# Kernel optimization log

Measured on AMD Instinct MI355X. Metric: run time of the kernel, lower is better.

Reference implementation:

```python
"""Hybrid autoregressive decoder trunk: 4 residual layers, all mixers causal.

Even layers: pre-RMSNorm -> one combined input projection whose columns are split
between token mixer A (chunked causal gMLP spatial gating, 8 channel groups) and
token mixer B (LongNet-style mixture of dilated sliding-window attentions, 8 heads,
QK-norm, NoPE) -> concat -> one output projection -> residual.
Odd layers: pre-RMSNorm -> token mixer C (chunked gated linear attention, GLA) ->
residual.
Every layer: pre-RMSNorm -> gated MLP with causal depthwise conv (width 3) on the
gate branch -> residual.

Input  x: (BATCH, SEQ, D_MODEL) float32 plus per-layer parameters.
Output   : (BATCH, SEQ, D_MODEL).
"""
import jax, jax.numpy as jnp
from jax import lax

D_MODEL = 1024
BATCH = 4
SEQ = 4096
DEPTH = 4

A_GROUPS = 8
A_GROUP_DIM = 64
A_WIDTH = A_GROUPS * A_GROUP_DIM
A_CHUNK = 128
B_HEADS = 8
B_HEAD_DIM = 64
B_WIDTH = B_HEADS * B_HEAD_DIM
B_BRANCHES = ((128, 1), (512, 4), (2048, 16))
B_BLOCK = 128
C_HEADS = 4
C_DK = 128
C_DV = 256
C_GATE_RANK = 16
C_TAU = 16.0
C_CHUNK = 64
D_FF = 2816
CONV_W = 3

EPS = 1e-6
NEG = -1e30
N_EVEN = (DEPTH + 1) // 2
N_ODD = DEPTH // 2
EVEN_IN = 2 * A_WIDTH + 3 * B_WIDTH
ODD_IN = 2 * C_HEADS * C_DK + 2 * C_HEADS * C_DV + C_GATE_RANK


def rms_norm(x, g):
    xf = x.astype(jnp.float32)
    return xf * lax.rsqrt(jnp.mean(xf * xf, -1, keepdims=True) + EPS) * g.astype(jnp.float32)


def layer_norm(x, g, b):
    xf = x.astype(jnp.float32)
    mu = jnp.mean(xf, -1, keepdims=True)
    xc = xf - mu
    return xc * lax.rsqrt(jnp.mean(xc * xc, -1, keepdims=True) + EPS) * g + b


def causal_dwconv(h, w, b):
    S = h.shape[1]
    hp = jnp.pad(h, ((0, 0), (CONV_W - 1, 0), (0, 0)))
    out = b
    for k in range(CONV_W):
        out = out + hp[:, k:k + S] * w[k]
    return out


def chunked_gmlp(u, v, ln_g, ln_b, w_s, b_s):
    Bn, S, _ = u.shape
    nc = S // A_CHUNK
    vn = layer_norm(v, ln_g, ln_b).reshape(Bn, nc, A_CHUNK, A_GROUPS, A_GROUP_DIM)
    causal = jnp.tril(jnp.ones((A_CHUNK, A_CHUNK), dtype=bool))
    ws = jnp.where(causal[None], w_s.astype(jnp.float32), 0.0)
    mixed = jnp.einsum('gts,bnsgc->bntgc', ws, vn) + b_s.astype(jnp.float32).T[:, :, None]
    return u.astype(jnp.float32) * mixed.reshape(Bn, S, A_WIDTH)


def dilated_branch(q, k, v, window, dilation):
    """q, k, v: (B, H, S, hd) float32. Query t attends to t, t-d, ..., t-window.
    Keys are gathered by stride: positions m*d + r form residue subsequences, on
    which the pattern is a causal band of width window//d, evaluated in 128-blocks
    (current + previous block). Returns normalised output and log-denominator."""
    Bn, H, S, hd = q.shape
    span = dilation * B_BLOCK
    Sp = -(-S // span) * span
    M = Sp // dilation
    nb = M // B_BLOCK
    n_back = window // dilation

    def to_blocks(t):
        t = jnp.pad(t, ((0, 0), (0, 0), (0, Sp - S), (0, 0)))
        t = t.reshape(Bn, H, M, dilation, hd)
        t = jnp.moveaxis(t, 3, 2)
        return t.reshape(Bn, H, dilation, nb, B_BLOCK, hd)

    def band(t):
        tp = jnp.pad(t, ((0, 0), (0, 0), (0, 0), (1, 0), (0, 0), (0, 0)))
        return jnp.concatenate([tp[:, :, :, :-1], tp[:, :, :, 1:]], axis=4)

    qb = to_blocks(q)
    kk = band(to_blocks(k))
    vv = band(to_blocks(v))

    i = jnp.arange(B_BLOCK)[:, None]
    j = jnp.arange(2 * B_BLOCK)[None, :]
    dist = B_BLOCK + i - j
    in_band = (dist >= 0) & (dist <= n_back)
    valid = in_band[None] & ((jnp.arange(nb) > 0)[:, None, None] | (j >= B_BLOCK)[None])

    s = jnp.einsum('bhrnic,bhrnjc->bhrnij', qb, kk) * (hd ** -0.5)
    s = jnp.where(valid, s, NEG)
    m = jnp.max(s, -1, keepdims=True)
    p = jnp.exp(s - m)
    den = jnp.sum(p, -1)
    o = jnp.einsum('bhrnij,bhrnjc->bhrnic', p, vv) / den[..., None]
    lse = m[..., 0] + jnp.log(den)

    def from_blocks(t):
        tail = t.shape[5:]
        t = t.reshape((Bn, H, dilation, M) + tail)
        t = jnp.moveaxis(t, 2, 3).reshape((Bn, H, Sp) + tail)
        return t[:, :, :S]

    return from_blocks(o), from_blocks(lse)


def even_mixer(h, w_in, a_ln_g, a_ln_b, a_ws, a_bs, q_g, k_g, w_out):
    Bn, S, _ = h.shape
    z = h @ w_in
    u, v, q, k, vb = jnp.split(
        z, [A_WIDTH, 2 * A_WIDTH, 2 * A_WIDTH + B_WIDTH, 2 * A_WIDTH + 2 * B_WIDTH], axis=-1)
    a_out = chunked_gmlp(jax.nn.gelu(u, approximate=False), jax.nn.gelu(v, approximate=False),
                         a_ln_g, a_ln_b, a_ws, a_bs)

    def heads(t):
        return t.reshape(Bn, S, B_HEADS, B_HEAD_DIM).transpose(0, 2, 1, 3)

    qh = rms_norm(heads(q), q_g)
    kh = rms_norm(heads(k), k_g)
    vh = heads(vb).astype(jnp.float32)
    outs, lses = [], []
    for window, dilation in B_BRANCHES:
        o_r, l_r = dilated_branch(qh, kh, vh, window, dilation)
        outs.append(o_r)
        lses.append(l_r)
    wts = jax.nn.softmax(jnp.stack(lses), axis=0)
    o = jnp.einsum('rbhs,rbhsc->bhsc', wts, jnp.stack(outs))
    b_out = o.transpose(0, 2, 1, 3).reshape(Bn, S, B_WIDTH)
    return jnp.concatenate([a_out, b_out], axis=-1).astype(h.dtype) @ w_out


def gla_chunked(q, k, v, log_a):
    Bn, H, S, dk = q.shape
    dv = v.shape[-1]
    nc = S // C_CHUNK

    def rs(t):
        return t.reshape(Bn, H, nc, C_CHUNK, t.shape[-1])

    q, k, v, log_a = rs(q), rs(k), rs(v), rs(log_a)
    b = jnp.cumsum(log_a, axis=3)
    b_last = b[:, :, :, -1:]
    q_t = q * jnp.exp(b)
    k_t = k * jnp.exp(-b)
    k_s = k * jnp.exp(b_last - b)
    causal = jnp.tril(jnp.ones((C_CHUNK, C_CHUNK), dtype=bool))
    attn = jnp.where(causal, jnp.einsum('bhnik,bhnjk->bhnij', q_t, k_t), 0.0)
    o_intra = jnp.einsum('bhnij,bhnjv->bhniv', attn, v)
    kv = jnp.einsum('bhnjk,bhnjv->bhnkv', k_s, v)
    decay = jnp.exp(b_last[:, :, :, 0])

    def step(state, inp):
        kv_n, d_n = inp
        return d_n[..., None] * state + kv_n, state

    init = jnp.zeros((Bn, H, dk, dv), jnp.float32)
    _, states = lax.scan(step, init, (jnp.moveaxis(kv, 2, 0), jnp.moveaxis(decay, 2, 0)))
    states = jnp.moveaxis(states, 0, 2)
    o_inter = jnp.einsum('bhnik,bhnkv->bhniv', q_t, states)
    return (o_intra + o_inter).reshape(Bn, H, S, dv)


def gla_mixer(h, w_in, w_a2, b_a, head_g, w_out):
    Bn, S, _ = h.shape
    hk, hv = C_HEADS * C_DK, C_HEADS * C_DV
    z = h @ w_in
    q, k, v, r, ga = jnp.split(z, [hk, 2 * hk, 2 * hk + hv, 2 * hk + 2 * hv], axis=-1)

    def heads(t, dh):
        return t.reshape(Bn, S, C_HEADS, dh).transpose(0, 2, 1, 3).astype(jnp.float32)

    log_a = jax.nn.log_sigmoid((ga @ w_a2 + b_a).astype(jnp.float32)) / C_TAU
    o = gla_chunked(heads(q, C_DK) * (C_DK ** -0.5), heads(k, C_DK), heads(v, C_DV),
                    heads(log_a, C_DK))
    o = rms_norm(o, head_g)
    o = o.transpose(0, 2, 1, 3).reshape(Bn, S, hv) * jax.nn.silu(r.astype(jnp.float32))
    return o.astype(h.dtype) @ w_out


def conv_ffn(h, w_gate, w_up, conv_w, conv_b, w_down):
    g = causal_dwconv(h @ w_gate, conv_w, conv_b)
    return (jax.nn.silu(g) * (h @ w_up)) @ w_down


def setup_inputs(seed: int = 0) -> dict:
    key = jax.random.key(seed)
    ks = iter(jax.random.split(key, 32))

    def nrm(shape, scale):
        return jax.random.normal(next(ks), shape, jnp.float32) * scale

    res = (2 * DEPTH) ** -0.5
    return {
        "x": nrm((BATCH, SEQ, D_MODEL), 1.0),
        "norm_mix_g": 1.0 + nrm((DEPTH, D_MODEL), 0.1),
        "norm_ffn_g": 1.0 + nrm((DEPTH, D_MODEL), 0.1),
        "ev_w_in": nrm((N_EVEN, D_MODEL, EVEN_IN), D_MODEL ** -0.5),
        "ev_a_ln_g": 1.0 + nrm((N_EVEN, A_WIDTH), 0.1),
        "ev_a_ln_b": nrm((N_EVEN, A_WIDTH), 0.02),
        "ev_a_ws": nrm((N_EVEN, A_GROUPS, A_CHUNK, A_CHUNK), A_CHUNK ** -0.5),
        "ev_a_bs": 1.0 + nrm((N_EVEN, A_GROUPS, A_CHUNK), 0.1),
        "ev_q_g": 1.0 + nrm((N_EVEN, B_HEAD_DIM), 0.1),
        "ev_k_g": 1.0 + nrm((N_EVEN, B_HEAD_DIM), 0.1),
        "ev_w_out": nrm((N_EVEN, A_WIDTH + B_WIDTH, D_MODEL), (A_WIDTH + B_WIDTH) ** -0.5 * res),
        "od_w_in": nrm((N_ODD, D_MODEL, ODD_IN), D_MODEL ** -0.5),
        "od_w_a2": nrm((N_ODD, C_GATE_RANK, C_HEADS * C_DK), C_GATE_RANK ** -0.5),
        "od_b_a": nrm((N_ODD, C_HEADS * C_DK), 0.5),
        "od_head_g": 1.0 + nrm((N_ODD, C_DV), 0.1),
        "od_w_out": nrm((N_ODD, C_HEADS * C_DV, D_MODEL), (C_HEADS * C_DV) ** -0.5 * res),
        "ffn_w_gate": nrm((DEPTH, D_MODEL, D_FF), D_MODEL ** -0.5),
        "ffn_w_up": nrm((DEPTH, D_MODEL, D_FF), D_MODEL ** -0.5),
        "ffn_conv_w": nrm((DEPTH, CONV_W, D_FF), CONV_W ** -0.5),
        "ffn_conv_b": nrm((DEPTH, D_FF), 0.02),
        "ffn_w_down": nrm((DEPTH, D_FF, D_MODEL), D_FF ** -0.5 * res),
    }


def reference(x, norm_mix_g, norm_ffn_g,
              ev_w_in, ev_a_ln_g, ev_a_ln_b, ev_a_ws, ev_a_bs, ev_q_g, ev_k_g, ev_w_out,
              od_w_in, od_w_a2, od_b_a, od_head_g, od_w_out,
              ffn_w_gate, ffn_w_up, ffn_conv_w, ffn_conv_b, ffn_w_down):
    for layer in range(DEPTH):
        h = rms_norm(x, norm_mix_g[layer]).astype(x.dtype)
        if layer % 2 == 0:
            e = layer // 2
            mix = even_mixer(h, ev_w_in[e], ev_a_ln_g[e], ev_a_ln_b[e], ev_a_ws[e], ev_a_bs[e],
                             ev_q_g[e], ev_k_g[e], ev_w_out[e])
        else:
            o = layer // 2
            mix = gla_mixer(h, od_w_in[o], od_w_a2[o], od_b_a[o], od_head_g[o], od_w_out[o])
        x = x + mix.astype(x.dtype)
        h = rms_norm(x, norm_ffn_g[layer]).astype(x.dtype)
        x = x + conv_ffn(h, ffn_w_gate[layer], ffn_w_up[layer], ffn_conv_w[layer],
                         ffn_conv_b[layer], ffn_w_down[layer]).astype(x.dtype)
    return x
```

## Files before the change

kernel.hip:

```cpp
#include <hip/hip_runtime.h>
#include <cstdio>
#include <cstdint>

#define LAS __attribute__((address_space(3)))
#define GAS __attribute__((address_space(1)))
typedef unsigned short bf16_t;
typedef short bf16x8 __attribute__((ext_vector_type(8)));
typedef float f32x4 __attribute__((ext_vector_type(4)));
typedef float f32x2 __attribute__((ext_vector_type(2)));
typedef unsigned u32x4 __attribute__((ext_vector_type(4)));
typedef unsigned u32x2 __attribute__((ext_vector_type(2)));

constexpr int D = 1024, BATCH = 4, SEQ = 4096, M = BATCH * SEQ, DEPTH = 4;
constexpr int EV_N = 2560, OD_N = 3072, OD_NSRC = 3088, FF = 2816, GU_N = 2 * FF;
constexpr float EPS = 1e-6f;

constexpr size_t MiB = 1u << 20;
constexpr size_t WS_CTL = 0, CTL_ZERO_BYTES = 1 * MiB;
constexpr size_t WS_RSQ = 1 * MiB;
constexpr size_t WS_LNP = 2 * MiB;
constexpr size_t WS_GA = 3 * MiB;
constexpr size_t WS_HALO = 4 * MiB;
constexpr size_t WS_FIXP = 6 * MiB;
constexpr size_t WS_FIXU = 8 * MiB;
constexpr size_t WS_SMALLW = 10 * MiB;
constexpr size_t WS_WMIX = 12 * MiB;
constexpr size_t OFF_EVIN = 0, OFF_EVOUT = 10 * MiB, OFF_ODIN = 14 * MiB, OFF_ODOUT = 26 * MiB;
constexpr size_t WS_WFFN = 42 * MiB;
constexpr size_t OFF_WDOWN = 11 * MiB;
constexpr size_t WS_XB = 60 * MiB;
constexpr size_t WS_Z = 92 * MiB;
constexpr size_t WS_AUX = 188 * MiB;
constexpr size_t WS_END = 252 * MiB;
constexpr int CW_BAR = 4096;

constexpr int NWAVES = 8;
__device__ __forceinline__ unsigned f2bf(float f) { unsigned u = __builtin_bit_cast(unsigned, f); return (u + 0x7fffu + ((u >> 16) & 1u)) >> 16; }
__device__ __forceinline__ unsigned pk2(float lo, float hi) { return f2bf(lo) | (f2bf(hi) << 16); }
__device__ __forceinline__ float bf2f(unsigned short h) { return __builtin_bit_cast(float, (unsigned)h << 16); }
typedef __bf16 bf2_t __attribute__((ext_vector_type(2)));
__device__ __forceinline__ unsigned cvt_pk_bf16(float lo, float hi) { const bf2_t r = __builtin_convertvector((f32x2){lo, hi}, bf2_t); return __builtin_bit_cast(unsigned, r); }
__device__ __forceinline__ float silu_f(float x) { return x * __builtin_amdgcn_rcpf(1.0f + __expf(-x)); }
__device__ __forceinline__ f32x2 gelu_pk(f32x2 v) {
    const f32x2 av = __builtin_elementwise_abs(v), d = av * 0.2316418882f + 1.0f;
    f32x2 t; t.x = __builtin_amdgcn_rcpf(d.x); t.y = __builtin_amdgcn_rcpf(d.y);
    f32x2 q = t * 0.5307027145f + (-0.7265760135f); q = q * t + 0.7107068705f; q = q * t + (-0.142248368f); q = q * t + 0.127414796f; q = q * t;
    const f32x2 s = (v * v) * (-0.72134752044f);
    f32x2 e; e.x = __builtin_amdgcn_exp2f(s.x); e.y = __builtin_amdgcn_exp2f(s.y);
    const f32x2 m = v * (q * e), r = v - m;
    f32x2 o; o.x = v.x < 0.f ? m.x : r.x; o.y = v.y < 0.f ? m.y : r.y; return o;
}
__device__ __forceinline__ f32x4 gelu4(f32x4 v) { f32x2 a = gelu_pk((f32x2){v[0], v[1]}), b = gelu_pk((f32x2){v[2], v[3]}); return (f32x4){a.x, a.y, b.x, b.y}; }
__device__ __forceinline__ float sum4(f32x4 v) { return (v[0] + v[1]) + (v[2] + v[3]); }
__device__ __forceinline__ float dot4(f32x4 v) { return (v[0] * v[0] + v[1] * v[1]) + (v[2] * v[2] + v[3] * v[3]); }
__device__ __forceinline__ u32x4 pack8(f32x4 a, f32x4 b) { u32x4 w; w.x = cvt_pk_bf16(a[0], a[1]); w.y = cvt_pk_bf16(a[2], a[3]); w.z = cvt_pk_bf16(b[0], b[1]); w.w = cvt_pk_bf16(b[2], b[3]); return w; }

namespace pg8 {
constexpr int BM = 256, BK = 64, HALF = 128, HTB = HALF * BK * 2, STAGE_BYTES = 8 * HTB, NXCD = 8, WGM = 8;
__host__ __device__ __forceinline__ int lds_byte(int r, int c) { const int st = (r >> 4) * 2 + (c >> 5), rr = r & 15, cc = c & 31, ob = rr * 64 + cc * 2; return st * 1024 + (ob ^ (((ob >> 9) & 1) << 5)); }
__host__ __device__ __forceinline__ void stage_rc(int b, int& R, int& C) { const int st = b / 1024, sb = b % 1024, swz = sb ^ (((sb >> 9) & 1) << 5); R = (st >> 1) * 16 + swz / 64; C = (st & 1) * 32 + (swz % 64) / 2; }
__host__ __device__ __forceinline__ int perm32(int rho) { const int n = rho >> 4, i = rho & 15; return 8 * (i >> 2) + 4 * n + (i & 3); }
struct Unit { int pm, pn; };
struct Gemm { const bf16_t* A; const bf16_t* Bt; int M, N, K, lda; };
struct StaticOrder {
    int nM, nN, nwg, G, c;
    __device__ void init(int M_, int N_, int G_, int c_) { nM = M_ / BM; nN = N_ / BM; nwg = nM * nN; G = G_; c = c_; }
    __device__ bool next(int i, Unit& u) const {
        const long L = (long)i * G + c; if (L >= nwg) return false;
        int wgid = (int)L; { const int q = nwg / NXCD, r = nwg % NXCD, xcd = wgid % NXCD, off = wgid / NXCD; wgid = (xcd < r ? xcd * (q + 1) : r * (q + 1) + (xcd - r) * q) + off; }
        const int nig = WGM * nN, gid = wgid / nig, fm = gid * WGM, gsz = (nM - fm) < WGM ? (nM - fm) : WGM;
        u.pm = fm + ((wgid % nig) % gsz); u.pn = (wgid % nig) / gsz; return true;
    }
};
template <class Epi>
__device__ __forceinline__ void gemm_phase(LAS unsigned char* lds, const Gemm g, const StaticOrder& S, const Epi& E, const int tid) {
    const int wid = __builtin_amdgcn_readfirstlane(tid >> 6), lane = tid & 63, wr = wid >> 2, wc = wid & 3, fr = lane & 15, fq = lane >> 4;
    const int K = g.K, nt = K / BK, lda = g.lda;
    unsigned voffA[2], voffB[2];
#pragma unroll
    for (int i = 0; i < 2; ++i) { int R, C; stage_rc(tid * 16 + i * 8192, R, C); const int Rb = (R & ~31) + perm32(R & 31);
        voffA[i] = (unsigned)(R * lda + C) * 2u; voffB[i] = (unsigned)(Rb * K + C) * 2u; }
    const size_t kstep = (size_t)(BK * 2);
    const size_t hstepA = (size_t)HALF * lda * 2, hstepB = (size_t)HALF * K * 2;
    const size_t tstepA = 2 * hstepA, tstepB = 2 * hstepB;
    const unsigned ldsw = (unsigned)wid * 1024u;
    const int aoff = lds_byte(wr * 64 + fr, fq * 8), boff = lds_byte(wc * 32 + fr, fq * 8);
// ... 62 lines not shown
    PG8_BAR;
#undef PG8_SA
#undef PG8_SB
#undef PG8_STAGE
#undef PG8_LDA
#undef PG8_LDB
#undef PG8_MMA
#undef PG8_WAIT_V
#undef PG8_WAIT_L
#undef PG8_BAR
#undef PG8_SCHED
}
}
using pg8::Unit;

__device__ __forceinline__ void row_rstd(const GAS float* rsq, int rowb, int fq, float (&rs)[2][4]) {
#pragma unroll
    for (int ai = 0; ai < 2; ++ai)
#pragma unroll
        for (int m = 0; m < 4; ++m) {
            const int row = rowb + ai * 128 + m * 16;
            const f32x4 p = *(const GAS f32x4*)(rsq + (size_t)row * 16 + 4 * fq);
            float s = sum4(p); s += __shfl_xor(s, 16); s += __shfl_xor(s, 32);
            rs[ai][m] = rsqrtf(s * (1.0f / 1024.0f) + EPS);
        }
}

struct EpiEvenIn {
    GAS bf16_t* Z; const GAS float* rsq; GAS float* lnp; const GAS float* qg; const GAS float* kg;
    __device__ __forceinline__ void operator()(const f32x4 (&acc)[2][2][4][2], const Unit& u, int wr, int wc, int fr, int fq) const {
        asm volatile("" : "+v"(fr), "+v"(fq));
        const int rowb = u.pm * 256 + wr * 64 + fr, kind = u.pn >> 1;
        float rs[2][4]; row_rstd(rsq, rowb, fq, rs);
        if (kind == 1 || kind == 3) {
            const GAS float* g = (kind == 1) ? qg : kg; const float sc = (kind == 1) ? 0.125f : 1.0f;
            f32x4 gv[2][2];
#pragma unroll
            for (int bj = 0; bj < 2; ++bj)
#pragma unroll
                for (int n = 0; n < 2; ++n) gv[bj][n] = *(const GAS f32x4*)(g + 32 * bj + 8 * fq + 4 * n) * sc;
#pragma unroll
            for (int ai = 0; ai < 2; ++ai)
#pragma unroll
                for (int m = 0; m < 4; ++m) {
                    float ss = 0.f;
#pragma unroll
                    for (int bj = 0; bj < 2; ++bj)
#pragma unroll
                        for (int n = 0; n < 2; ++n) ss += dot4(acc[ai][bj][m][n]);
                    ss += __shfl_xor(ss, 16); ss += __shfl_xor(ss, 32);
                    const float r = rs[ai][m], rh = rsqrtf(ss * r * r * (1.0f / 64.0f) + EPS) * r;
                    GAS bf16_t* rowp = Z + (size_t)(rowb + ai * 128 + m * 16) * EV_N + u.pn * 256 + 64 * wc + 8 * fq;
#pragma unroll
                    for (int bj = 0; bj < 2; ++bj) *(GAS u32x4*)(rowp + 32 * bj) = pack8(acc[ai][bj][m][0] * rh * gv[bj][0], acc[ai][bj][m][1] * rh * gv[bj][1]);
                }
// ... 10 lines not shown
                        f32x4 v0 = acc[ai][bj][m][0] * r, v1 = acc[ai][bj][m][1] * r;
                        if (kind != 4) { v0 = gelu4(v0); v1 = gelu4(v1); }
                        if (kind == 2) { s1 += sum4(v0) + sum4(v1); s2 += dot4(v0) + dot4(v1); }
                        *(GAS u32x4*)(rowp + 128 * bj) = pack8(v0, v1);
                    }
                    if (kind == 2) {
                        s1 += __shfl_xor(s1, 16); s1 += __shfl_xor(s1, 32); s2 += __shfl_xor(s2, 16); s2 += __shfl_xor(s2, 32);
                        if (fq == 0) *(GAS f32x2*)(lnp + ((size_t)row * 8 + (u.pn & 1) * 4 + wc) * 2) = (f32x2){s1, s2};
                    }
                }
        }
    }
};

struct EpiOddIn {
    GAS bf16_t* Z; const GAS float* rsq;
    __device__ __forceinline__ void operator()(const f32x4 (&acc)[2][2][4][2], const Unit& u, int wr, int wc, int fr, int fq) const {
        asm volatile("" : "+v"(fr), "+v"(fq));
        const int rowb = u.pm * 256 + wr * 64 + fr;
        float rs[2][4]; row_rstd(rsq, rowb, fq, rs);
        const float sc = (u.pn < 2) ? 0.08838834764831845f : 1.0f; const bool act = (u.pn >= 8);
#pragma unroll
        for (int ai = 0; ai < 2; ++ai)
#pragma unroll
            for (int m = 0; m < 4; ++m) {
                const float r = rs[ai][m] * sc;
                GAS bf16_t* rowp = Z + (size_t)(rowb + ai * 128 + m * 16) * OD_N + u.pn * 256 + 32 * wc + 8 * fq;
#pragma unroll
                for (int bj = 0; bj < 2; ++bj) {
                    f32x4 v0 = acc[ai][bj][m][0] * r, v1 = acc[ai][bj][m][1] * r;
                    if (act) {
#pragma unroll
                        for (int e = 0; e < 4; ++e) { v0[e] = silu_f(v0[e]); v1[e] = silu_f(v1[e]); }
                    }
                    *(GAS u32x4*)(rowp + 128 * bj) = pack8(v0, v1);
// ... 17 lines not shown
                for (int bj = 0; bj < 2; ++bj) {
                    const f32x4 o0 = *(const GAS f32x4*)(xin + off + 128 * bj) + acc[ai][bj][m][0], o1 = *(const GAS f32x4*)(xin + off + 128 * bj + 4) + acc[ai][bj][m][1];
                    *(GAS f32x4*)(xout + off + 128 * bj) = o0; *(GAS f32x4*)(xout + off + 128 * bj + 4) = o1;
                    *(GAS u32x4*)(xb + off + 128 * bj) = pack8(o0, o1);
                    ss += dot4(o0) + dot4(o1);
                }
                ss += __shfl_xor(ss, 16); ss += __shfl_xor(ss, 32);
                if (fq == 0) rsq[(size_t)row * 16 + u.pn * 4 + wc] = ss;
            }
    }
};

#define DPP_MOV(old, src, ctrl, bc) __builtin_bit_cast(float, __builtin_amdgcn_update_dpp(__builtin_bit_cast(int, (float)(old)), __builtin_bit_cast(int, (float)(src)), (ctrl), 0xf, 0xf, (bc)))

struct EpiF1 {
    GAS bf16_t* H; const GAS float* rsq; const GAS float* cw; const GAS float* cb; GAS float* halo; GAS float* fixp; GAS float* fixu; LAS float* ldsx;
    __device__ __forceinline__ void operator()(const f32x4 (&acc)[2][2][4][2], const Unit& u, int wr, int wc, int fr, int fq) const {
        asm volatile("" : "+v"(fr), "+v"(fq));
        const int rowb = u.pm * 256 + wr * 64 + fr, ch0 = u.pn * 128 + 32 * wc + 8 * fq, lc = 32 * wc + 8 * fq;
        float rs[2][4]; row_rstd(rsq, rowb, fq, rs);
        f32x4 w0[2], w1[2], w2[2], bb[2];
#pragma unroll
        for (int n = 0; n < 2; ++n) { w0[n] = *(const GAS f32x4*)(cw + ch0 + 4 * n); w1[n] = *(const GAS f32x4*)(cw + FF + ch0 + 4 * n); w2[n] = *(const GAS f32x4*)(cw + 2 * FF + ch0 + 4 * n); bb[n] = *(const GAS f32x4*)(cb + ch0 + 4 * n); }
        if (fr >= 14) {
#pragma unroll
            for (int ai = 0; ai < 2; ++ai)
#pragma unroll
                for (int n = 0; n < 2; ++n) {
                    const f32x4 gvl = acc[ai][0][3][n] * rs[ai][3];
                    *(LAS f32x4*)(ldsx + ((ai * 2 + wr) * 2 + (fr - 14)) * 128 + lc + 4 * n) = gvl;
                    if (ai == 1 && wr == 1) *(GAS f32x4*)(halo + ((size_t)u.pm * 2 + (fr - 14)) * FF + ch0 + 4 * n) = gvl;
                }
        }
        asm volatile("s_waitcnt lgkmcnt(0)" ::: "memory"); __builtin_amdgcn_s_barrier(); asm volatile("" ::: "memory");
        const bool fix = (u.pm & 15) != 0;
#pragma unroll
        for (int ai = 0; ai < 2; ++ai) {
            const int blk = ai * 2 + wr;
// ... 257 lines not shown
        const f32x4 hg = *(const f32x4*)(head_g + 4 * lane);
        bf16_t* sr = Z + (size_t)m * OD_N + 2048 + 256 * h + 4 * lane;
        bf16_t* dst = Z + (size_t)m * OD_N + 1024 + 256 * h + 4 * lane;
        u32x2 w; w.x = pk2(o[0] * rstd * hg[0] * bf2f(sr[0]), o[1] * rstd * hg[1] * bf2f(sr[1])); w.y = pk2(o[2] * rstd * hg[2] * bf2f(sr[2]), o[3] * rstd * hg[3] * bf2f(sr[3]));
        *(u32x2*)dst = w;
    }
}


typedef short s16x4 __attribute__((ext_vector_type(4)));
__device__ __forceinline__ bf16x8 tr_pair(const LAS unsigned char* p0, const LAS unsigned char* p1) {
    const s16x4 lo = __builtin_amdgcn_ds_read_tr16_b64_v4i16((LAS s16x4*)p0), hi = __builtin_amdgcn_ds_read_tr16_b64_v4i16((LAS s16x4*)p1);
    return __builtin_shufflevector(lo, hi, 0, 1, 2, 3, 4, 5, 6, 7);
}
constexpr int AT_KSTR = 144, AT_VSTR = 160, AT_VOFF = 256 * AT_KSTR;
__device__ __forceinline__ void attn_item(LAS unsigned char* lds, GAS bf16_t* Z, const int dlog, const int idx, const bool final, GAS bf16_t* Pout, GAS float* Lout,
                                          const GAS bf16_t* P1, const GAS bf16_t* P2, const GAS float* L1, const GAS float* L2, const int tid) {
    const int lane = tid & 63, w = __builtin_amdgcn_readfirstlane(tid >> 6), fr = lane & 15, g = lane >> 4;
    const int nbl = 5 - dlog, bh = idx >> 5, b = bh >> 3, h = bh & 7, rn = idx & 31, r = rn >> nbl, n = rn & ((1 << nbl) - 1);
    const size_t mb = (size_t)b * SEQ;
#pragma unroll
    for (int pass = 0; pass < 4; ++pass) {
        const int row = pass * 64 + (tid >> 3), ch = tid & 7, tok = (((128 * (n - 1) + row)) << dlog) + r;
        u32x4 kv = (u32x4){0u, 0u, 0u, 0u}, vv = (u32x4){0u, 0u, 0u, 0u};
        if (tok >= 0) { const GAS bf16_t* src = Z + (mb + tok) * EV_N + 64 * h + 8 * ch; kv = *(const GAS u32x4*)(src + 1536); vv = *(const GAS u32x4*)(src + 2048); }
        *(LAS u32x4*)(lds + row * AT_KSTR + 16 * ch) = kv;
        *(LAS u32x4*)(lds + AT_VOFF + row * AT_VSTR + 16 * ch) = vv;
    }
    const int tq = ((128 * n + 16 * w + fr) << dlog) + r;
    const GAS bf16_t* qp = Z + (mb + tq) * EV_N + 512 + 64 * h;
    const bf16x8 q0 = *(const GAS bf16x8*)(qp + 8 * g), q1 = *(const GAS bf16x8*)(qp + 32 + 8 * g);
    __syncthreads();
    f32x4 st[9];
#pragma unroll
    for (int kt = 0; kt < 9; ++kt) {
        const LAS unsigned char* kr = lds + (16 * w + 16 * kt + fr) * AT_KSTR + 16 * g;
        const bf16x8 a0 = *(const LAS bf16x8*)kr, a1 = *(const LAS bf16x8*)(kr + 64);
        f32x4 c = (f32x4){0.f, 0.f, 0.f, 0.f};
        c = __builtin_amdgcn_mfma_f32_16x16x32_bf16(a0, q0, c, 0, 0, 0);
        c = __builtin_amdgcn_mfma_f32_16x16x32_bf16(a1, q1, c, 0, 0, 0);
        st[kt] = c;
    }
    float mx = -1e30f;
#pragma unroll
    for (int kt = 0; kt < 9; ++kt) {
        const bool tv = (n > 0) || (kt >= 8 - w);
#pragma unroll
// ... 36 lines not shown
        const float mm = fmaxf(lse, fmaxf(l1, l2)), e0 = __expf(lse - mm), e1 = __expf(l1 - mm), e2 = __expf(l2 - mm), rs = 1.0f / (e0 + e1 + e2);
        const float w0 = e0 * rs * inv, w1 = e1 * rs, w2 = e2 * rs;
        const GAS bf16_t* p1 = P1 + (mb + tq) * 512 + 64 * h + 4 * g; const GAS bf16_t* p2 = P2 + (mb + tq) * 512 + 64 * h + 4 * g;
        GAS bf16_t* op = Z + (mb + tq) * EV_N + 512 + 64 * h + 4 * g;
#pragma unroll
        for (int dt = 0; dt < 4; ++dt) {
            const u32x2 a = *(const GAS u32x2*)(p1 + 16 * dt), c = *(const GAS u32x2*)(p2 + 16 * dt);
            const float r0 = w0 * ot[dt][0] + w1 * bf2f((unsigned short)(a.x & 0xffffu)) + w2 * bf2f((unsigned short)(c.x & 0xffffu));
            const float r1 = w0 * ot[dt][1] + w1 * bf2f((unsigned short)(a.x >> 16)) + w2 * bf2f((unsigned short)(c.x >> 16));
            const float r2 = w0 * ot[dt][2] + w1 * bf2f((unsigned short)(a.y & 0xffffu)) + w2 * bf2f((unsigned short)(c.y & 0xffffu));
            const float r3 = w0 * ot[dt][3] + w1 * bf2f((unsigned short)(a.y >> 16)) + w2 * bf2f((unsigned short)(c.y >> 16));
            u32x2 o; o.x = cvt_pk_bf16(r0, r1); o.y = cvt_pk_bf16(r2, r3); *(GAS u32x2*)(op + 16 * dt) = o;
        }
    }
    __syncthreads();
}
constexpr int GM_STR = 160;
__device__ __forceinline__ void gmlp_item(LAS unsigned char* lds, GAS bf16_t* Z, const GAS float* LNP, const GAS float* ln_g, const GAS float* ln_b, const GAS bf16_t* Wbf, const GAS float* bs, const int item, const int tid) {
    const int lane = tid & 63, w = __builtin_amdgcn_readfirstlane(tid >> 6), fr = lane & 15, g4 = lane >> 4;
    const int chunk = item >> 3, g = item & 7, m0 = chunk * 128;
    {
        const int s = tid >> 2, c0 = (tid & 3) * 16; const size_t row = m0 + s;
        float s1 = 0.f, s2 = 0.f;
#pragma unroll
        for (int k = 0; k < 4; ++k) { const f32x4 p = *(const GAS f32x4*)(LNP + row * 16 + 4 * k); s1 += p[0] + p[2]; s2 += p[1] + p[3]; }
        const float mean = s1 * (1.f / 512.f), var = s2 * (1.f / 512.f) - mean * mean, rstd = rsqrtf(var + EPS);
        const GAS bf16_t* gp = Z + row * EV_N + 1024 + 64 * g + c0;
#pragma unroll
        for (int hh = 0; hh < 2; ++hh) {
            const u32x4 raw = *(const GAS u32x4*)(gp + 8 * hh);
// ... 221 lines not shown
    for (int ks = 0; ks < 16; ++ks) c = __builtin_amdgcn_mfma_f32_16x16x32_bf16(*(const GAS bf16x8*)(ap + 32 * ks), *(const GAS bf16x8*)(bp + 32 * ks), c, 0, 0, 0);
    LAS float* pl = (LAS float*)lds;
#pragma unroll
    for (int e = 0; e < 4; ++e) pl[(kh * 64 + 16 * tt + 4 * g + e) * 16 + fr] = c[e];
    __syncthreads();
    for (int i = tid; i < 64 * 16; i += NWAVES * 64) {
        const int t = i >> 4; const size_t row = (size_t)64 * grp + t;
        float s = 0.f;
#pragma unroll
        for (int q = 0; q < 4; ++q) s += sum4(*(const GAS f32x4*)(RSQ + row * 16 + 4 * q));
        GA[row * 16 + (i & 15)] = (pl[i] + pl[1024 + i]) * rsqrtf(s * (1.0f / 1024.0f) + EPS);
    }
    __syncthreads();
}

constexpr int RING_BYTES = 131072, LDSCTL_OFF = RING_BYTES, MISC_OFF = LDSCTL_OFF + 320, LDSX_OFF = RING_BYTES + 1024, LDS_BYTES = 147456;
constexpr int NPHASE = 1 + 8 * DEPTH;
struct Args { const float* in[21]; float* out; unsigned char* ws; int ph_lo, ph_hi, li, pad; };

#define GIN(i) ((const GAS float*)inp[i])
__global__ void __launch_bounds__(NWAVES * 64, 2) mega(Args args) {
    extern __shared__ __attribute__((aligned(16))) unsigned char lds_raw[];
    LAS unsigned char* lds = (LAS unsigned char*)lds_raw;
    volatile LAS unsigned* MISC = (volatile LAS unsigned*)(lds + MISC_OFF);
    const int G = gridDim.x;
    unsigned* ctl = (unsigned*)(args.ws + WS_CTL);
    for (int u = threadIdx.x; u < (LDS_BYTES - LDSCTL_OFF) / 4; u += NWAVES * 64) ((LAS unsigned*)(lds + LDSCTL_OFF))[u] = 0u;
    __syncthreads();
    XcdBarrier bar = xcd_barrier_post(ctl + CW_BAR + args.li * XCD_BAR_WORDS, MISC + 8);

    typedef const float* cfp_t;
// ... 38 lines not shown
#pragma unroll
                for (int j = 0; j < 4; ++j) { v[j] = xr[64 * j]; s += dot4(v[j]); }
#pragma unroll
                for (int o = 1; o < 64; o <<= 1) s += __shfl_xor(s, o);
                u32x2* o8 = (u32x2*)(XB + (size_t)m * D) + lane;
#pragma unroll
                for (int j = 0; j < 4; ++j) { u32x2 w; w.x = pk2(v[j][0], v[j][1]); w.y = pk2(v[j][2], v[j][3]); o8[64 * j] = w; }
                if (lane < 16) RSQ[(size_t)m * 16 + lane] = (lane == 0) ? s : 0.f;
            }
        } else {
            const int L = (ph - 1) >> 3, sub = (ph - 1) & 7, e = L >> 1; const bool even = (L & 1) == 0;
            if (sub == 0) {
                pg8::StaticOrder S;
                if (even) {
                    pg8::Gemm g{(const bf16_t*)XB, (const bf16_t*)(ws + WS_WMIX + OFF_EVIN) + (size_t)e * EV_N * D, M, EV_N, D, D}; S.init(M, EV_N, G, (int)blockIdx.x);
                    EpiEvenIn E{Z, RSQ, LNP, GIN(8) + e * 64, GIN(9) + e * 64};
                    pg8::gemm_phase<EpiEvenIn>(lds, g, S, E, tid);
                } else {
                    pg8::Gemm g{(const bf16_t*)XB, (const bf16_t*)(ws + WS_WMIX + OFF_ODIN) + (size_t)e * OD_N * D, M, OD_N, D, D}; S.init(M, OD_N, G, (int)blockIdx.x);
                    EpiOddIn E{Z, RSQ};
                    pg8::gemm_phase<EpiOddIn>(lds, g, S, E, tid);
                    for (int grp = blockIdx.x; grp < M / 64; grp += G) ga_group(lds, XB, RSQ, (const GAS bf16_t*)(ws + WS_SMALLW + 512 * 1024) + (size_t)e * 16 * D, (GAS float*)(ws + WS_GA), grp, tid);
                }
            } else if (sub == 1) {
                if (even) {
                    GAS bf16_t* P1 = (GAS bf16_t*)(ws + WS_AUX); GAS bf16_t* P2 = (GAS bf16_t*)(ws + WS_AUX + 16 * MiB); GAS float* L1 = (GAS float*)(ws + WS_AUX + 32 * MiB); GAS float* L2 = L1 + (size_t)M * 8;
                    for (int it = blockIdx.x; it < 3072; it += G) {
                        if (it < 1024) attn_item(lds, Z, 0, it, false, P1, L1, nullptr, nullptr, nullptr, nullptr, tid);
                        else if (it < 2048) attn_item(lds, Z, 2, it - 1024, false, P2, L2, nullptr, nullptr, nullptr, nullptr, tid);
                        else gmlp_item(lds, Z, LNP, GIN(4) + e * 512, GIN(5) + e * 512, (const GAS bf16_t*)(ws + WS_SMALLW) + (size_t)e * 8 * 128 * 128, GIN(7) + e * 8 * 128, it - 2048, tid);
                    }
                } else {
                    for (int it = blockIdx.x; it < 1024; it += G) gla_g1_item(lds, Z, (const GAS float*)(ws + WS_GA), GIN(12) + (size_t)e * 16 * 512, GIN(13) + e * 512, (GAS bf16_t*)(ws + WS_AUX), LNP, it, tid);
                }
            } else if (sub == 2 && even) {
                const GAS bf16_t* P1 = (const GAS bf16_t*)(ws + WS_AUX); const GAS bf16_t* P2 = (const GAS bf16_t*)(ws + WS_AUX + 16 * MiB); const GAS float* L1 = (const GAS float*)(ws + WS_AUX + 32 * MiB); const GAS float* L2 = L1 + (size_t)M * 8;
                for (int it = blockIdx.x; it < 1024; it += G) attn_item(lds, Z, 4, it, true, nullptr, nullptr, P1, P2, L1, L2, tid);
            } else if (sub == 2) {
                gla_scan((GAS bf16_t*)(ws + WS_AUX), LNP, tid, G);
            } else if (sub == 3) {
                for (int it = blockIdx.x; it < 1024; it += G) gla_g3_item(lds, Z, (const GAS float*)(ws + WS_GA), GIN(12) + (size_t)e * 16 * 512, GIN(13) + e * 512, (const GAS bf16_t*)(ws + WS_AUX), GIN(14) + e * 256, it, tid);
            } else if (sub == 4 || sub == 7) {
                if (sub == 4) {
                    constexpr int I_GU = 8 * (GU_N / 128), I_DN = (FF / 128) * 8;
                    const GAS float* wg = GIN(16) + (size_t)L * D * FF; const GAS float* wu = GIN(17) + (size_t)L * D * FF; const GAS float* wd = GIN(20) + (size_t)L * FF * D;
                    for (int it = blockIdx.x; it < I_GU + I_DN; it += G) {
                        if (it < I_GU) conv_block_item(lds, wg, wu, FF, D, GU_N, GIN(2) + (size_t)L * D, WGU, 2, it, tid);
                        else conv_block_item(lds, wd, nullptr, D, FF, D, nullptr, WDN, 0, it - I_GU, tid);
                    }
                    __syncthreads();
                }
                pg8::StaticOrder S; S.init(M, D, G, (int)blockIdx.x);
// ... 9 lines not shown
                            Z[(size_t)(pm * 256 + j) * FF + c] = (bf16_t)f2bf(silu_f(pre) * FIXU[((size_t)pm * 2 + j) * FF + c]);
                        }
                    }
                    asm volatile("s_waitcnt vmcnt(0)" ::: "memory"); __syncthreads();
                }
                pg8::Gemm g;
                if (sub == 7) g = pg8::Gemm{(const bf16_t*)Z, (const bf16_t*)WDN, M, D, FF, FF};
                else if (even) g = pg8::Gemm{(const bf16_t*)Z, (const bf16_t*)(ws + WS_WMIX + OFF_EVOUT) + (size_t)e * D * D, M, D, D, EV_N};
                else g = pg8::Gemm{(const bf16_t*)(Z + 1024), (const bf16_t*)(ws + WS_WMIX + OFF_ODOUT) + (size_t)e * D * D, M, D, D, OD_N};
                const GAS float* xin = (L == 0 && sub == 4) ? GIN(0) : (const GAS float*)X;
                EpiRes E{xin, X, XB, RSQ};
                pg8::gemm_phase<EpiRes>(lds, g, S, E, tid);
            } else if (sub == 5) {
                pg8::StaticOrder S; S.init(M, GU_N, G, (int)blockIdx.x);
                pg8::Gemm g{(const bf16_t*)XB, (const bf16_t*)WGU, M, GU_N, D, D};
                EpiF1 E{Z, RSQ, GIN(18) + (size_t)L * 3 * FF, GIN(19) + (size_t)L * FF, HALO, FIXP, FIXU, (LAS float*)(lds + LDSX_OFF)};
                pg8::gemm_phase<EpiF1>(lds, g, S, E, tid);
            }
        }
    }
}

extern "C" void kernel_launch(void* const* d_in, const int* in_sizes, int n_in, void* d_out, int out_size, void* d_ws, size_t ws_size, hipStream_t stream) {
    static int grid = 0;
    if (grid == 0) {
        if (n_in != 21 || out_size != M * D || ws_size < WS_END) { fprintf(stderr, "kernel_launch: unexpected shapes (n_in %d out %d ws %zu)\n", n_in, out_size, ws_size); grid = -1; return; }
        int dev = 0, cus = 0, per_cu = 0;
        hipGetDevice(&dev); hipDeviceGetAttribute(&cus, hipDeviceAttributeMultiprocessorCount, dev);
        hipFuncSetAttribute((const void*)mega, hipFuncAttributeMaxDynamicSharedMemorySize, LDS_BYTES);
        hipOccupancyMaxActiveBlocksPerMultiprocessor(&per_cu, (const void*)mega, NWAVES * 64, LDS_BYTES);
        (void)hipGetLastError();
// ... 16 lines not shown
```

Measured before the change: 2.419 ms.

## Stage row rstd and epilogue params in LDS; prefetch attention tiles across items

Before the GEMM phases, each block computes the per-row RMS reciprocal for its 2048-row slice (chosen by blockIdx & 7) and stores it in LDS. The QK-norm gains and the FFN conv weights and biases are staged there too, so the epilogues no longer do per-tile global loads, shuffles and rsqrt. The attention phases are restructured into a loop that loads the next item's K/V/Q into registers while the current item computes. The 1024 gMLP items now run after both attention passes instead of sharing one interleaved schedule with them. The changes raise LDS to 160 KiB and register pressure. The rstd slice assumes each block's M tiles always satisfy pm & 7 == blockIdx & 7, and the parameter staging assumes few units per block.

```diff
diff --git a/kernel.hip b/kernel.hip
--- a/kernel.hip
+++ b/kernel.hip
@@ -35,6 +35,7 @@
 constexpr int CW_BAR = 4096;
 
 constexpr int NWAVES = 8;
+constexpr int RSTD_OFF_ = 131072 + 5120, PAR_OFF_ = 131072 + 13312;
 __device__ __forceinline__ unsigned f2bf(float f) { unsigned u = __builtin_bit_cast(unsigned, f); return (u + 0x7fffu + ((u >> 16) & 1u)) >> 16; }
 __device__ __forceinline__ unsigned pk2(float lo, float hi) { return f2bf(lo) | (f2bf(hi) << 16); }
 __device__ __forceinline__ float bf2f(unsigned short h) { return __builtin_bit_cast(float, (unsigned)h << 16); }
@@ -60,7 +61,7 @@
 __host__ __device__ __forceinline__ int lds_byte(int r, int c) { const int st = (r >> 4) * 2 + (c >> 5), rr = r & 15, cc = c & 31, ob = rr * 64 + cc * 2; return st * 1024 + (ob ^ (((ob >> 9) & 1) << 5)); }
 __host__ __device__ __forceinline__ void stage_rc(int b, int& R, int& C) { const int st = b / 1024, sb = b % 1024, swz = sb ^ (((sb >> 9) & 1) << 5); R = (st >> 1) * 16 + swz / 64; C = (st & 1) * 32 + (swz % 64) / 2; }
 __host__ __device__ __forceinline__ int perm32(int rho) { const int n = rho >> 4, i = rho & 15; return 8 * (i >> 2) + 4 * n + (i & 3); }
-struct Unit { int pm, pn; };
+struct Unit { int pm, pn, ui; };
 struct Gemm { const bf16_t* A; const bf16_t* Bt; int M, N, K, lda; };
 struct StaticOrder {
     int nM, nN, nwg, G, c;
@@ -69,7 +70,7 @@
         const long L = (long)i * G + c; if (L >= nwg) return false;
         int wgid = (int)L; { const int q = nwg / NXCD, r = nwg % NXCD, xcd = wgid % NXCD, off = wgid / NXCD; wgid = (xcd < r ? xcd * (q + 1) : r * (q + 1) + (xcd - r) * q) + off; }
         const int nig = WGM * nN, gid = wgid / nig, fm = gid * WGM, gsz = (nM - fm) < WGM ? (nM - fm) : WGM;
-        u.pm = fm + ((wgid % nig) % gsz); u.pn = (wgid % nig) / gsz; return true;
+        u.pm = fm + ((wgid % nig) % gsz); u.pn = (wgid % nig) / gsz; u.ui = i; return true;
     }
 };
 template <class Epi>
@@ -162,31 +163,38 @@
 }
 using pg8::Unit;
 
-__device__ __forceinline__ void row_rstd(const GAS float* rsq, int rowb, int fq, float (&rs)[2][4]) {
+__device__ __forceinline__ void row_rstd(const LAS float* rstd, int lrow, float (&rs)[2][4]) {
 #pragma unroll
     for (int ai = 0; ai < 2; ++ai)
 #pragma unroll
-        for (int m = 0; m < 4; ++m) {
-            const int row = rowb + ai * 128 + m * 16;
-            const f32x4 p = *(const GAS f32x4*)(rsq + (size_t)row * 16 + 4 * fq);
-            float s = sum4(p); s += __shfl_xor(s, 16); s += __shfl_xor(s, 32);
-            rs[ai][m] = rsqrtf(s * (1.0f / 1024.0f) + EPS);
-        }
+        for (int m = 0; m < 4; ++m) rs[ai][m] = rstd[lrow + ai * 128 + m * 16];
+}
+__device__ __forceinline__ void stage_rstd(LAS unsigned char* lds, const GAS float* rsq, const int tid, const int extra) {
+    LAS float* out = (LAS float*)(lds + RSTD_OFF_);
+    const size_t r0 = (size_t)2048 * (blockIdx.x & 7);
+    f32x4 p[4][4];
+#pragma unroll
+    for (int j = 0; j < 4; ++j)
+#pragma unroll
+        for (int q = 0; q < 4; ++q) p[j][q] = *(const GAS f32x4*)(rsq + (r0 + tid + 512 * j) * 16 + 4 * q);
+#pragma unroll
+    for (int j = 0; j < 4; ++j) out[tid + 512 * j] = rsqrtf(((sum4(p[j][0]) + sum4(p[j][1])) + (sum4(p[j][2]) + sum4(p[j][3]))) * (1.0f / 1024.0f) + EPS);
+    (void)extra;
 }
 
 struct EpiEvenIn {
-    GAS bf16_t* Z; const GAS float* rsq; GAS float* lnp; const GAS float* qg; const GAS float* kg;
+    GAS bf16_t* Z; const LAS float* rstd; GAS float* lnp; const LAS float* qkg;
     __device__ __forceinline__ void operator()(const f32x4 (&acc)[2][2][4][2], const Unit& u, int wr, int wc, int fr, int fq) const {
         asm volatile("" : "+v"(fr), "+v"(fq));
         const int rowb = u.pm * 256 + wr * 64 + fr, kind = u.pn >> 1;
-        float rs[2][4]; row_rstd(rsq, rowb, fq, rs);
+        float rs[2][4]; row_rstd(rstd, (u.pm & 7) * 256 + wr * 64 + fr, rs);
         if (kind == 1 || kind == 3) {
-            const GAS float* g = (kind == 1) ? qg : kg; const float sc = (kind == 1) ? 0.125f : 1.0f;
+            const LAS float* g = qkg + ((kind == 1) ? 0 : 64);
             f32x4 gv[2][2];
 #pragma unroll
             for (int bj = 0; bj < 2; ++bj)
 #pragma unroll
-                for (int n = 0; n < 2; ++n) gv[bj][n] = *(const GAS f32x4*)(g + 32 * bj + 8 * fq + 4 * n) * sc;
+                for (int n = 0; n < 2; ++n) gv[bj][n] = *(const LAS f32x4*)(g + 32 * bj + 8 * fq + 4 * n);
 #pragma unroll
             for (int ai = 0; ai < 2; ++ai)
 #pragma unroll
@@ -227,11 +235,11 @@
 };
 
 struct EpiOddIn {
-    GAS bf16_t* Z; const GAS float* rsq;
+    GAS bf16_t* Z; const LAS float* rstd;
     __device__ __forceinline__ void operator()(const f32x4 (&acc)[2][2][4][2], const Unit& u, int wr, int wc, int fr, int fq) const {
         asm volatile("" : "+v"(fr), "+v"(fq));
         const int rowb = u.pm * 256 + wr * 64 + fr;
-        float rs[2][4]; row_rstd(rsq, rowb, fq, rs);
+        float rs[2][4]; row_rstd(rstd, (u.pm & 7) * 256 + wr * 64 + fr, rs);
         const float sc = (u.pn < 2) ? 0.08838834764831845f : 1.0f; const bool act = (u.pn >= 8);
 #pragma unroll
         for (int ai = 0; ai < 2; ++ai)
@@ -279,14 +287,15 @@
 #define DPP_MOV(old, src, ctrl, bc) __builtin_bit_cast(float, __builtin_amdgcn_update_dpp(__builtin_bit_cast(int, (float)(old)), __builtin_bit_cast(int, (float)(src)), (ctrl), 0xf, 0xf, (bc)))
 
 struct EpiF1 {
-    GAS bf16_t* H; const GAS float* rsq; const GAS float* cw; const GAS float* cb; GAS float* halo; GAS float* fixp; GAS float* fixu; LAS float* ldsx;
+    GAS bf16_t* H; const LAS float* rstd; const LAS float* par; GAS float* halo; GAS float* fixp; GAS float* fixu; LAS float* ldsx;
     __device__ __forceinline__ void operator()(const f32x4 (&acc)[2][2][4][2], const Unit& u, int wr, int wc, int fr, int fq) const {
         asm volatile("" : "+v"(fr), "+v"(fq));
         const int rowb = u.pm * 256 + wr * 64 + fr, ch0 = u.pn * 128 + 32 * wc + 8 * fq, lc = 32 * wc + 8 * fq;
-        float rs[2][4]; row_rstd(rsq, rowb, fq, rs);
+        float rs[2][4]; row_rstd(rstd, (u.pm & 7) * 256 + wr * 64 + fr, rs);
         f32x4 w0[2], w1[2], w2[2], bb[2];
-#pragma unroll
-        for (int n = 0; n < 2; ++n) { w0[n] = *(const GAS f32x4*)(cw + ch0 + 4 * n); w1[n] = *(const GAS f32x4*)(cw + FF + ch0 + 4 * n); w2[n] = *(const GAS f32x4*)(cw + 2 * FF + ch0 + 4 * n); bb[n] = *(const GAS f32x4*)(cb + ch0 + 4 * n); }
+        const LAS float* pp = par + u.ui * 512 + lc;
+#pragma unroll
+        for (int n = 0; n < 2; ++n) { w0[n] = *(const LAS f32x4*)(pp + 4 * n); w1[n] = *(const LAS f32x4*)(pp + 128 + 4 * n); w2[n] = *(const LAS f32x4*)(pp + 256 + 4 * n); bb[n] = *(const LAS f32x4*)(pp + 384 + 4 * n); }
         if (fr >= 14) {
 #pragma unroll
             for (int ai = 0; ai < 2; ++ai)
@@ -574,23 +583,42 @@
     return __builtin_shufflevector(lo, hi, 0, 1, 2, 3, 4, 5, 6, 7);
 }
 constexpr int AT_KSTR = 144, AT_VSTR = 160, AT_VOFF = 256 * AT_KSTR;
-__device__ __forceinline__ void attn_item(LAS unsigned char* lds, GAS bf16_t* Z, const int dlog, const int idx, const bool final, GAS bf16_t* Pout, GAS float* Lout,
-                                          const GAS bf16_t* P1, const GAS bf16_t* P2, const GAS float* L1, const GAS float* L2, const int tid) {
-    const int lane = tid & 63, w = __builtin_amdgcn_readfirstlane(tid >> 6), fr = lane & 15, g = lane >> 4;
+struct AttnPre { u32x4 k[4], v[4]; bf16x8 q0, q1; };
+__device__ __forceinline__ void attn_load(const GAS bf16_t* Z, const int dlog, const int idx, const int tid, AttnPre& P) {
+    const int lane = tid & 63, w = tid >> 6, fr = lane & 15, g = lane >> 4;
     const int nbl = 5 - dlog, bh = idx >> 5, b = bh >> 3, h = bh & 7, rn = idx & 31, r = rn >> nbl, n = rn & ((1 << nbl) - 1);
     const size_t mb = (size_t)b * SEQ;
 #pragma unroll
     for (int pass = 0; pass < 4; ++pass) {
         const int row = pass * 64 + (tid >> 3), ch = tid & 7, tok = (((128 * (n - 1) + row)) << dlog) + r;
-        u32x4 kv = (u32x4){0u, 0u, 0u, 0u}, vv = (u32x4){0u, 0u, 0u, 0u};
-        if (tok >= 0) { const GAS bf16_t* src = Z + (mb + tok) * EV_N + 64 * h + 8 * ch; kv = *(const GAS u32x4*)(src + 1536); vv = *(const GAS u32x4*)(src + 2048); }
-        *(LAS u32x4*)(lds + row * AT_KSTR + 16 * ch) = kv;
-        *(LAS u32x4*)(lds + AT_VOFF + row * AT_VSTR + 16 * ch) = vv;
+        P.k[pass] = (u32x4){0u, 0u, 0u, 0u}; P.v[pass] = (u32x4){0u, 0u, 0u, 0u};
+        if (tok >= 0) { const GAS bf16_t* src = Z + (mb + tok) * EV_N + 64 * h + 8 * ch; P.k[pass] = *(const GAS u32x4*)(src + 1536); P.v[pass] = *(const GAS u32x4*)(src + 2048); }
     }
     const int tq = ((128 * n + 16 * w + fr) << dlog) + r;
     const GAS bf16_t* qp = Z + (mb + tq) * EV_N + 512 + 64 * h;
-    const bf16x8 q0 = *(const GAS bf16x8*)(qp + 8 * g), q1 = *(const GAS bf16x8*)(qp + 32 + 8 * g);
-    __syncthreads();
+    P.q0 = *(const GAS bf16x8*)(qp + 8 * g); P.q1 = *(const GAS bf16x8*)(qp + 32 + 8 * g);
+}
+template <bool FINAL>
+__device__ __forceinline__ void attn_run(LAS unsigned char* lds, GAS bf16_t* Z, const int dlog, const int idx0, const int count, const int stride, GAS bf16_t* Pout, GAS float* Lout,
+                                         const GAS bf16_t* P1, const GAS bf16_t* P2, const GAS float* L1, const GAS float* L2, const int tid) {
+    constexpr bool final = FINAL;
+    const int lane = tid & 63, w = __builtin_amdgcn_readfirstlane(tid >> 6), fr = lane & 15, g = lane >> 4;
+    AttnPre P;
+    if (count > 0) attn_load(Z, dlog, idx0, tid, P);
+    for (int it_ = 0; it_ < count; ++it_) {
+    const int idx = idx0 + it_ * stride;
+    const int nbl = 5 - dlog, bh = idx >> 5, b = bh >> 3, h = bh & 7, rn = idx & 31, r = rn >> nbl, n = rn & ((1 << nbl) - 1);
+    const size_t mb = (size_t)b * SEQ;
+#pragma unroll
+    for (int pass = 0; pass < 4; ++pass) {
+        const int row = pass * 64 + (tid >> 3), ch = tid & 7;
+        *(LAS u32x4*)(lds + row * AT_KSTR + 16 * ch) = P.k[pass];
+        *(LAS u32x4*)(lds + AT_VOFF + row * AT_VSTR + 16 * ch) = P.v[pass];
+    }
+    const bf16x8 q0 = P.q0, q1 = P.q1;
+    const int tq = ((128 * n + 16 * w + fr) << dlog) + r;
+    __syncthreads();
+    if (it_ + 1 < count) attn_load(Z, dlog, idx + stride, tid, P);
     f32x4 st[9];
 #pragma unroll
     for (int kt = 0; kt < 9; ++kt) {
@@ -657,6 +685,7 @@
         }
     }
     __syncthreads();
+    }
 }
 constexpr int GM_STR = 160;
 __device__ __forceinline__ void gmlp_item(LAS unsigned char* lds, GAS bf16_t* Z, const GAS float* LNP, const GAS float* ln_g, const GAS float* ln_b, const GAS bf16_t* Wbf, const GAS float* bs, const int item, const int tid) {
@@ -908,7 +937,7 @@
     __syncthreads();
 }
 
-constexpr int RING_BYTES = 131072, LDSCTL_OFF = RING_BYTES, MISC_OFF = LDSCTL_OFF + 320, LDSX_OFF = RING_BYTES + 1024, LDS_BYTES = 147456;
+constexpr int RING_BYTES = 131072, LDSCTL_OFF = RING_BYTES, MISC_OFF = LDSCTL_OFF + 320, LDSX_OFF = RING_BYTES + 1024, RSTD_OFF = RING_BYTES + 5120, PAR_OFF = RING_BYTES + 13312, LDS_BYTES = 163840;
 constexpr int NPHASE = 1 + 8 * DEPTH;
 struct Args { const float* in[21]; float* out; unsigned char* ws; int ph_lo, ph_hi, li, pad; };
 
@@ -977,28 +1006,32 @@
                 pg8::StaticOrder S;
                 if (even) {
                     pg8::Gemm g{(const bf16_t*)XB, (const bf16_t*)(ws + WS_WMIX + OFF_EVIN) + (size_t)e * EV_N * D, M, EV_N, D, D}; S.init(M, EV_N, G, (int)blockIdx.x);
-                    EpiEvenIn E{Z, RSQ, LNP, GIN(8) + e * 64, GIN(9) + e * 64};
+                    stage_rstd(lds, RSQ, tid, 0);
+                    if (tid < 128) ((LAS float*)(lds + PAR_OFF))[tid] = (tid < 64) ? GIN(8)[e * 64 + tid] * 0.125f : GIN(9)[e * 64 + tid - 64];
+                    __syncthreads();
+                    EpiEvenIn E{Z, (const LAS float*)(lds + RSTD_OFF), LNP, (const LAS float*)(lds + PAR_OFF)};
                     pg8::gemm_phase<EpiEvenIn>(lds, g, S, E, tid);
                 } else {
                     pg8::Gemm g{(const bf16_t*)XB, (const bf16_t*)(ws + WS_WMIX + OFF_ODIN) + (size_t)e * OD_N * D, M, OD_N, D, D}; S.init(M, OD_N, G, (int)blockIdx.x);
-                    EpiOddIn E{Z, RSQ};
+                    stage_rstd(lds, RSQ, tid, 0);
+                    __syncthreads();
+                    EpiOddIn E{Z, (const LAS float*)(lds + RSTD_OFF)};
                     pg8::gemm_phase<EpiOddIn>(lds, g, S, E, tid);
                     for (int grp = blockIdx.x; grp < M / 64; grp += G) ga_group(lds, XB, RSQ, (const GAS bf16_t*)(ws + WS_SMALLW + 512 * 1024) + (size_t)e * 16 * D, (GAS float*)(ws + WS_GA), grp, tid);
                 }
             } else if (sub == 1) {
                 if (even) {
                     GAS bf16_t* P1 = (GAS bf16_t*)(ws + WS_AUX); GAS bf16_t* P2 = (GAS bf16_t*)(ws + WS_AUX + 16 * MiB); GAS float* L1 = (GAS float*)(ws + WS_AUX + 32 * MiB); GAS float* L2 = L1 + (size_t)M * 8;
-                    for (int it = blockIdx.x; it < 3072; it += G) {
-                        if (it < 1024) attn_item(lds, Z, 0, it, false, P1, L1, nullptr, nullptr, nullptr, nullptr, tid);
-                        else if (it < 2048) attn_item(lds, Z, 2, it - 1024, false, P2, L2, nullptr, nullptr, nullptr, nullptr, tid);
-                        else gmlp_item(lds, Z, LNP, GIN(4) + e * 512, GIN(5) + e * 512, (const GAS bf16_t*)(ws + WS_SMALLW) + (size_t)e * 8 * 128 * 128, GIN(7) + e * 8 * 128, it - 2048, tid);
-                    }
+                    const int cnt = (1024 - (int)blockIdx.x + G - 1) / G;
+                    attn_run<false>(lds, Z, 0, blockIdx.x, cnt, G, P1, L1, nullptr, nullptr, nullptr, nullptr, tid);
+                    attn_run<false>(lds, Z, 2, blockIdx.x, cnt, G, P2, L2, nullptr, nullptr, nullptr, nullptr, tid);
+                    for (int it = blockIdx.x; it < 1024; it += G) gmlp_item(lds, Z, LNP, GIN(4) + e * 512, GIN(5) + e * 512, (const GAS bf16_t*)(ws + WS_SMALLW) + (size_t)e * 8 * 128 * 128, GIN(7) + e * 8 * 128, it, tid);
                 } else {
                     for (int it = blockIdx.x; it < 1024; it += G) gla_g1_item(lds, Z, (const GAS float*)(ws + WS_GA), GIN(12) + (size_t)e * 16 * 512, GIN(13) + e * 512, (GAS bf16_t*)(ws + WS_AUX), LNP, it, tid);
                 }
             } else if (sub == 2 && even) {
                 const GAS bf16_t* P1 = (const GAS bf16_t*)(ws + WS_AUX); const GAS bf16_t* P2 = (const GAS bf16_t*)(ws + WS_AUX + 16 * MiB); const GAS float* L1 = (const GAS float*)(ws + WS_AUX + 32 * MiB); const GAS float* L2 = L1 + (size_t)M * 8;
-                for (int it = blockIdx.x; it < 1024; it += G) attn_item(lds, Z, 4, it, true, nullptr, nullptr, P1, P2, L1, L2, tid);
+                attn_run<true>(lds, Z, 4, blockIdx.x, (1024 - (int)blockIdx.x + G - 1) / G, G, nullptr, nullptr, P1, P2, L1, L2, tid);
             } else if (sub == 2) {
                 gla_scan((GAS bf16_t*)(ws + WS_AUX), LNP, tid, G);
             } else if (sub == 3) {
@@ -1038,7 +1071,13 @@
             } else if (sub == 5) {
                 pg8::StaticOrder S; S.init(M, GU_N, G, (int)blockIdx.x);
                 pg8::Gemm g{(const bf16_t*)XB, (const bf16_t*)WGU, M, GU_N, D, D};
-                EpiF1 E{Z, RSQ, GIN(18) + (size_t)L * 3 * FF, GIN(19) + (size_t)L * FF, HALO, FIXP, FIXU, (LAS float*)(lds + LDSX_OFF)};
+                stage_rstd(lds, RSQ, tid, 0);
+                {
+                    const GAS float* cw = GIN(18) + (size_t)L * 3 * FF; const GAS float* cb = GIN(19) + (size_t)L * FF; Unit pu;
+                    for (int i = 0; S.next(i, pu); ++i) { const int arr = tid >> 7, j = tid & 127; ((LAS float*)(lds + PAR_OFF))[i * 512 + tid] = (arr < 3) ? cw[arr * FF + 128 * pu.pn + j] : cb[128 * pu.pn + j]; }
+                }
+                __syncthreads();
+                EpiF1 E{Z, (const LAS float*)(lds + RSTD_OFF), (const LAS float*)(lds + PAR_OFF), HALO, FIXP, FIXU, (LAS float*)(lds + LDSX_OFF)};
                 pg8::gemm_phase<EpiF1>(lds, g, S, E, tid);
             }
         }
```

After: 2.375 ms. About the same (-1.8%).
